# Kernel tuning notes

Hardware: AMD Instinct MI355X
Metric: run time of the kernel (lower is better)

The kernel has to match this reference:

```python
"""Two-layer hybrid decoder trunk with parallel head groups (Hymba-style).

Each layer runs one pre-RMSNorm mixer sub-layer. A single combined input
projection feeds two head groups that read the same normalised input:
  * GLA group  : 4 heads of gated linear attention (key dim 64, value dim 128),
                 low-rank data-dependent forget gate, chunked causal form.
  * RWKV group : 8 heads of RWKV-7 time mixing (head size 64) with data-dependent
                 decay and the generalised delta-rule vector-valued state update.
Each group's output is multiplied by a SiLU gate path of its width (taken from
the same input projection). The gated outputs are concatenated (512 + 512 =
1024 mixing width) and sent through one output projection, then a plain
residual add. A final RMSNorm closes the trunk.

Inputs:  x (BATCH, SEQ, D_MODEL) float32 plus per-layer parameters stacked on a
         leading DEPTH axis.
Output:  (BATCH, SEQ, D_MODEL).
"""
import jax, jax.numpy as jnp
from jax import lax
import numpy as np

D_MODEL = 1024
BATCH = 2
SEQ = 8192
DEPTH = 2

D_MIX = D_MODEL
NORM_EPS = 1e-6

GLA_HEADS = 4
GLA_DK = 64
GLA_DV = 128
GLA_KW = GLA_HEADS * GLA_DK
GLA_VW = GLA_HEADS * GLA_DV
GLA_GATE_RANK = 16
GLA_TAU = 16.0
GLA_CHUNK = 64

RWKV_HEAD = 64
RWKV_W = D_MIX - GLA_VW
RWKV_HEADS = RWKV_W // RWKV_HEAD
RWKV_DECAY_RANK = 64
RWKV_A_RANK = 64
RWKV_GN_EPS = 64e-5

GLA_SPLITS = (GLA_KW, GLA_KW, GLA_VW, GLA_GATE_RANK, GLA_VW)
RWKV_SHIFT_SPLITS = (RWKV_W, RWKV_W, RWKV_W, RWKV_DECAY_RANK, RWKV_A_RANK)
GLA_IN = sum(GLA_SPLITS)
RWKV_SHIFT_W = sum(RWKV_SHIFT_SPLITS)
RWKV_IN = RWKV_SHIFT_W + RWKV_W
IN_WIDTH = GLA_IN + RWKV_IN


def _split(t, sizes):
    idx = np.cumsum(np.array(sizes))[:-1].tolist()
    return jnp.split(t, idx, axis=-1)


def _rmsnorm(x, w):
    xf = x.astype(jnp.float32)
    y = xf * lax.rsqrt(jnp.mean(xf * xf, axis=-1, keepdims=True) + NORM_EPS)
    return (y * w.astype(jnp.float32)).astype(x.dtype)


def _gla_chunked(q, k, v, log_a):
    """Causal gated linear attention, chunked form.
    q, k, log_a: (B, T, H, DK) float32; v: (B, T, H, DV). Returns (B, T, H, DV).
    S_t = diag(a_t) S_{t-1} + k_t^T v_t ;  o_t = q_t S_t."""
    B, T, H, DK = q.shape
    DV = v.shape[-1]
    C = GLA_CHUNK
    N = T // C

    def to_chunks(t):
        return t.reshape(B, N, C, H, t.shape[-1]).transpose(1, 0, 3, 2, 4)

    qc, kc, vc, gc = to_chunks(q), to_chunks(k), to_chunks(v), to_chunks(log_a)
    b = jnp.cumsum(gc, axis=3)
    b_last = b[:, :, :, -1:, :]
    q_in = qc * jnp.exp(b)
    k_in = kc * jnp.exp(-b)
    k_st = kc * jnp.exp(b_last - b)
    causal = jnp.tril(jnp.ones((C, C), dtype=bool))
    scores = jnp.einsum('nbhid,nbhjd->nbhij', q_in, k_in)
    scores = jnp.where(causal, scores, 0.0)
    o_intra = jnp.einsum('nbhij,nbhjv->nbhiv', scores, vc)
    d_state = jnp.einsum('nbhjd,nbhjv->nbhdv', k_st, vc)
    chunk_decay = jnp.exp(b_last[:, :, :, 0, :])

    def step(S, inp):
        dS, dec = inp
        return S * dec[..., None] + dS, S

    S0 = jnp.zeros((B, H, DK, DV), jnp.float32)
    _, S_prev = lax.scan(step, S0, (d_state, chunk_decay))
    o_inter = jnp.einsum('nbhid,nbhdv->nbhiv', q_in, S_prev)
    o = o_intra + o_inter
    return o.transpose(1, 0, 3, 2, 4).reshape(B, T, H, DV)


def _rwkv7_scan(r, decay, k, v, kk, a):
    """RWKV-7 generalised delta rule. All inputs (B, T, H, N) float32.
    S_t = S_{t-1} (diag(w_t) - kk_t^T (a_t * kk_t)) + v_t^T k_t ;  y_t = S_t r_t.
    S is (value dim, key dim)."""
    B, T, H, N = r.shape

    def step(S, inp):
        r_t, w_t, k_t, v_t, kk_t, a_t = inp
        sa = jnp.einsum('bhvk,bhk->bhv', S, -kk_t)
        S = (S * w_t[:, :, None, :]
             + sa[..., None] * (kk_t * a_t)[:, :, None, :]
             + v_t[..., None] * k_t[:, :, None, :])
        y = jnp.einsum('bhvk,bhk->bhv', S, r_t)
        return S, y

    xs = tuple(t.transpose(1, 0, 2, 3) for t in (r, decay, k, v, kk, a))
    S0 = jnp.zeros((B, H, N, N), jnp.float32)
    _, y = lax.scan(step, S0, xs)
    return y.transpose(1, 0, 2, 3)


def _hybrid_layer(x, norm_w, w_in, gla_gate_up, gla_gate_bias, gla_norm_w,
                  rwkv_mu, rwkv_w0, rwkv_w_up, rwkv_a0, rwkv_a_up, rwkv_k_k,
                  rwkv_k_a, rwkv_r_k, rwkv_ln_w, rwkv_ln_b, w_out):
    B, T, _ = x.shape
    f32 = jnp.float32
    h = _rmsnorm(x, norm_w)
    u = (h @ w_in).astype(f32)
    gla_u, rwkv_u = u[..., :GLA_IN], u[..., GLA_IN:]

    gq, gk, gv, glr, gg = _split(gla_u, GLA_SPLITS)
    log_a = jax.nn.log_sigmoid(glr @ gla_gate_up.astype(f32) + gla_gate_bias.astype(f32)) / GLA_TAU
    q = gq.reshape(B, T, GLA_HEADS, GLA_DK) * (GLA_DK ** -0.5)
    k = gk.reshape(B, T, GLA_HEADS, GLA_DK)
    v = gv.reshape(B, T, GLA_HEADS, GLA_DV)
    o = _gla_chunked(q, k, v, log_a.reshape(B, T, GLA_HEADS, GLA_DK))
    o = o * lax.rsqrt(jnp.mean(o * o, axis=-1, keepdims=True) + NORM_EPS) * gla_norm_w.astype(f32)
    gla_out = o.reshape(B, T, GLA_VW) * jax.nn.silu(gg)

    shifted_cols = rwkv_u[..., :RWKV_SHIFT_W]
    rg = rwkv_u[..., RWKV_SHIFT_W:]
    prev = jnp.pad(shifted_cols, ((0, 0), (1, 0), (0, 0)))[:, :-1]
    mixed = shifted_cols + (prev - shifted_cols) * rwkv_mu.astype(f32)
    r, rk, rv, wl, al = _split(mixed, RWKV_SHIFT_SPLITS)
    w = -jax.nn.softplus(-(rwkv_w0.astype(f32) + jnp.tanh(wl) @ rwkv_w_up.astype(f32))) - 0.5
    decay = jnp.exp(-jnp.exp(w))
    a = jax.nn.sigmoid(rwkv_a0.astype(f32) + al @ rwkv_a_up.astype(f32))
    kk = (rk * rwkv_k_k.astype(f32)).reshape(B, T, RWKV_HEADS, RWKV_HEAD)
    kk = kk / jnp.maximum(jnp.linalg.norm(kk, axis=-1, keepdims=True), 1e-12)
    rk = rk * (1.0 + (a - 1.0) * rwkv_k_a.astype(f32))
    hs = (B, T, RWKV_HEADS, RWKV_HEAD)
    r_h, k_h, v_h = r.reshape(hs), rk.reshape(hs), rv.reshape(hs)
    y = _rwkv7_scan(r_h, decay.reshape(hs), k_h, v_h, kk, a.reshape(hs))
    mu = jnp.mean(y, axis=-1, keepdims=True)
    var = jnp.mean(jnp.square(y - mu), axis=-1, keepdims=True)
    y = ((y - mu) * lax.rsqrt(var + RWKV_GN_EPS)).reshape(B, T, RWKV_W)
    y = y * rwkv_ln_w.astype(f32) + rwkv_ln_b.astype(f32)
    bonus = jnp.sum(r_h * k_h * rwkv_r_k.astype(f32), axis=-1, keepdims=True) * v_h
    rwkv_out = (y + bonus.reshape(B, T, RWKV_W)) * jax.nn.silu(rg)

    merged = jnp.concatenate([gla_out, rwkv_out], axis=-1).astype(x.dtype)
    return x + merged @ w_out


def setup_inputs(seed: int = 0) -> dict:
    key = jax.random.key(seed)
    ks = jax.random.split(key, 20)
    n = jax.random.normal
    L = DEPTH
    return {
        "x": n(ks[0], (BATCH, SEQ, D_MODEL), jnp.float32),
        "norm_w": 1.0 + 0.05 * n(ks[1], (L, D_MODEL), jnp.float32),
        "w_in": n(ks[2], (L, D_MODEL, IN_WIDTH), jnp.float32) * D_MODEL ** -0.5,
        "gla_gate_up": n(ks[3], (L, GLA_GATE_RANK, GLA_KW), jnp.float32) * GLA_GATE_RANK ** -0.5,
        "gla_gate_bias": 0.1 * n(ks[4], (L, GLA_KW), jnp.float32),
        "gla_norm_w": 1.0 + 0.05 * n(ks[5], (L, GLA_DV), jnp.float32),
        "rwkv_mu": jax.random.uniform(ks[6], (L, RWKV_SHIFT_W), jnp.float32),
        "rwkv_w0": jax.random.uniform(ks[7], (L, RWKV_W), jnp.float32, -6.0, -1.0),
        "rwkv_w_up": 0.1 * n(ks[8], (L, RWKV_DECAY_RANK, RWKV_W), jnp.float32),
        "rwkv_a0": 0.1 * n(ks[9], (L, RWKV_W), jnp.float32),
        "rwkv_a_up": 0.1 * n(ks[10], (L, RWKV_A_RANK, RWKV_W), jnp.float32),
        "rwkv_k_k": 0.85 + 0.05 * n(ks[11], (L, RWKV_W), jnp.float32),
        "rwkv_k_a": 1.0 + 0.05 * n(ks[12], (L, RWKV_W), jnp.float32),
        "rwkv_r_k": 0.1 * n(ks[13], (L, RWKV_HEADS, RWKV_HEAD), jnp.float32),
        "rwkv_ln_w": 1.0 + 0.05 * n(ks[14], (L, RWKV_W), jnp.float32),
        "rwkv_ln_b": 0.02 * n(ks[15], (L, RWKV_W), jnp.float32),
        "w_out": n(ks[16], (L, D_MIX, D_MODEL), jnp.float32) * D_MIX ** -0.5,
        "final_norm_w": 1.0 + 0.05 * n(ks[17], (D_MODEL,), jnp.float32),
    }


def reference(x, norm_w, w_in, gla_gate_up, gla_gate_bias, gla_norm_w, rwkv_mu,
              rwkv_w0, rwkv_w_up, rwkv_a0, rwkv_a_up, rwkv_k_k, rwkv_k_a,
              rwkv_r_k, rwkv_ln_w, rwkv_ln_b, w_out, final_norm_w):
    for l in range(DEPTH):
        x = _hybrid_layer(x, norm_w[l], w_in[l], gla_gate_up[l], gla_gate_bias[l],
                          gla_norm_w[l], rwkv_mu[l], rwkv_w0[l], rwkv_w_up[l],
                          rwkv_a0[l], rwkv_a_up[l], rwkv_k_k[l], rwkv_k_a[l],
                          rwkv_r_k[l], rwkv_ln_w[l], rwkv_ln_b[l], w_out[l])
    return _rmsnorm(x, final_norm_w)
```

## Files before the change

### kernel.hip

```cpp
#include <hip/hip_runtime.h>
#include <hip/hip_cooperative_groups.h>
#include <cstdio>
#include <cstdint>
namespace cg = cooperative_groups;
namespace pg8 {
#define PG8_LAS __attribute__((address_space(3)))
typedef unsigned short bf16_t;
typedef short bf16x8 __attribute__((ext_vector_type(8)));
typedef float f32x4 __attribute__((ext_vector_type(4)));
typedef unsigned u32x4 __attribute__((ext_vector_type(4)));
constexpr int BM = 256, BK = 64, HALF = 128, HTB = HALF * BK * 2  , STAGE_BYTES = 8 * HTB, NXCD = 8, WGM = 8;

__host__ __device__ __forceinline__ int lds_byte(int r, int c) { const int st = (r >> 4) * 2 + (c >> 5), rr = r & 15, cc = c & 31, ob = rr * 64 + cc * 2; return st * 1024 + (ob ^ (((ob >> 9) & 1) << 5)); }
__host__ __device__ __forceinline__ void stage_rc(int b, int& R, int& C) { const int st = b / 1024, sb = b % 1024, swz = sb ^ (((sb >> 9) & 1) << 5); R = (st >> 1) * 16 + swz / 64; C = (st & 1) * 32 + (swz % 64) / 2; }
__host__ __device__ __forceinline__ int perm32(int rho) { const int n = rho >> 4, i = rho & 15; return 8 * (i >> 2) + 4 * n + (i & 3); }

struct Unit { int pm, pn; };
struct Gemm { const bf16_t* A; const bf16_t* Bt; int M, N, K; };

struct StaticOrder {
    int nM, nN, nwg, G, c;
    __host__ __device__ void init(int M, int N, int G_, int c_) { nM = M / BM; nN = N / BM; nwg = nM * nN; G = G_; c = c_; }
    __host__ __device__ bool next(int i, Unit& u) const {
        const long L = (long)i * G + c; if (L >= nwg) return false;
// ... 166 lines not shown
struct EpiResid {
    static constexpr bool PERM = false, AFTER_DRAIN = false;
    const float* base; float* out; int ldc;
    __device__ __forceinline__ void operator()(const f32x4 (&acc)[2][2][4][2], const Unit& u, int wr, int wc, int fr, int fq) const {
        const int col0 = u.pn * BM + wc * 32 + 4 * fq;
#pragma unroll
        for (int ai = 0; ai < 2; ++ai)
#pragma unroll
            for (int m = 0; m < 4; ++m) { const size_t off = (size_t)(u.pm * BM + ai * HALF + wr * 64 + m * 16 + fr) * ldc + col0;
#pragma unroll
                for (int bj = 0; bj < 2; ++bj)
#pragma unroll
                    for (int n = 0; n < 2; ++n) { const f32x4 b = *(const f32x4*)(base + off + bj * HALF + n * 16); *(f32x4*)(out + off + bj * HALF + n * 16) = b + acc[ai][bj][m][n]; } }
    }
};
struct EpiRmsRes {
    static constexpr bool PERM = false, AFTER_DRAIN = true;
    const float* base; float* out; bf16_t* xn; const float* w; float* slots; unsigned* cnt; int ldc; int mode;
    __device__ __forceinline__ void fused(f32x4 (&acc)[2][2][4][2], const Unit& u, int wr, int wc, int fr, int fq, PG8_LAS unsigned char* lds, int wid, int lane) const {
        const int col0 = u.pn * BM + wc * 32 + 4 * fq;
        PG8_LAS float* P = (PG8_LAS float*)lds; PG8_LAS float* S = (PG8_LAS float*)(lds + 4096);
#pragma unroll
        for (int ai = 0; ai < 2; ++ai)
#pragma unroll
            for (int m = 0; m < 4; ++m) { const size_t off = (size_t)(u.pm * BM + ai * HALF + wr * 64 + m * 16 + fr) * ldc + col0; float s = 0.f;
#pragma unroll
                for (int bj = 0; bj < 2; ++bj)
#pragma unroll
                    for (int n = 0; n < 2; ++n) { const f32x4 v = acc[ai][bj][m][n] + *(const f32x4*)(base + off + bj * HALF + n * 16); acc[ai][bj][m][n] = v; s += (v[0] * v[0] + v[1] * v[1]) + (v[2] * v[2] + v[3] * v[3]); }
                s += __shfl_xor(s, 16); s += __shfl_xor(s, 32);
// ... 28 lines not shown
                    for (int n = 0; n < 2; ++n) { const f32x4 v = acc[ai][bj][m][n]; const f32x4 nv = v * rs * wv[bj][n];
                        if (mode == 0) { *(f32x4*)(out + off + bj * HALF + n * 16) = v; typedef unsigned u32x2v __attribute__((ext_vector_type(2))); u32x2v pk; pk.x = cvt_pk_bf16(nv[0], nv[1]); pk.y = cvt_pk_bf16(nv[2], nv[3]);
                            *(u32x2v*)(xn + off + bj * HALF + n * 16) = pk; }
                        else *(f32x4*)(out + off + bj * HALF + n * 16) = nv; } }
    }
};
}
constexpr int NWAVES = 8, NTHR = 512;
constexpr int BATCH = 2, T = 8192, D = 1024, M = BATCH * T, MH = T;
constexpr int NIN = 3728, NPAD = 3840;
constexpr int C_GQ = 0, C_GK = 256, C_GV = 512, C_GLR = 1024, C_GG = 1040, C_R = 1552, C_K = 2064, C_V = 2576, C_WL = 3088, C_AL = 3152, C_RG = 3216;
constexpr size_t MiB = 1u << 20;
constexpr size_t WS_WIN = 1 * MiB, WIN_BYTES = (size_t)NPAD * D * 2;
constexpr size_t WS_WOUT = 16 * MiB, WOUT_BYTES = (size_t)D * D * 2;
constexpr size_t WS_XN = 20 * MiB;
constexpr size_t WS_U = 52 * MiB;
constexpr size_t WS_SLOTS = 220 * MiB;
constexpr size_t WS_END = 256 * MiB;
constexpr int LDS_BYTES = 147456;

typedef unsigned short bf16;
typedef unsigned v4u __attribute__((ext_vector_type(4)));
typedef float f32x4 __attribute__((ext_vector_type(4)));
#define LDS_WAIT() asm volatile("s_waitcnt lgkmcnt(0)" ::: "memory")
#define LBAR() do { asm volatile("s_waitcnt lgkmcnt(0)" ::: "memory"); __builtin_amdgcn_s_barrier(); asm volatile("" ::: "memory"); } while (0)
__device__ __forceinline__ float bf2f(unsigned h) { return __uint_as_float(h << 16); }
__device__ __forceinline__ unsigned f2bf(float f) { unsigned u = __float_as_uint(f); return (u + 0x7fffu + ((u >> 16) & 1u)) >> 16; }
typedef __bf16 bf16x2_t __attribute__((ext_vector_type(2)));
typedef float f32x2_t __attribute__((ext_vector_type(2)));
__device__ __forceinline__ unsigned pk2(float lo, float hi) { const f32x2_t v = {lo, hi}; const bf16x2_t b = __builtin_convertvector(v, bf16x2_t); return __builtin_bit_cast(unsigned, b); }
__device__ __forceinline__ float wave_sum(float v) {
#pragma unroll
    for (int o = 1; o < 64; o <<= 1) v += __shfl_xor(v, o);
    return v;
// ... 61 lines not shown
    const f32x4* xr = (const f32x4*)xrow + lane; const f32x4* wr = (const f32x4*)w + lane;
    f32x4 v[4]; float s = 0.f;
#pragma unroll
    for (int j = 0; j < 4; ++j) { v[j] = xr[64 * j]; s += (v[j].x * v[j].x + v[j].y * v[j].y) + (v[j].z * v[j].z + v[j].w * v[j].w); }
    const float rs = rsqrtf(wave_sum(s) * (1.f / D) + 1e-6f);
#pragma unroll
    for (int j = 0; j < 4; ++j) { const f32x4 ww = wr[64 * j]; f32x4 o = v[j] * rs * ww;
        if (of32) ((f32x4*)of32 + lane)[64 * j] = o;
        else ((unsigned long long*)obf + lane)[64 * j] = (unsigned long long)pk2(o.x, o.y) | ((unsigned long long)pk2(o.z, o.w) << 32); }
}

constexpr int PITCH = 72, FP = 68, TP = 20;
constexpr int OFF_TW = 0, OFF_AL = 9216, OFF_ARK = 18432, OFF_XA = 27648, OFF_XW = 45056, OFF_AT = 63488, OFF_RT = 72704, OFF_BH = 81920, OFF_KH = 91136,
              OFF_BBT = 100352, OFF_KBT = 109568, OFF_VT = 118784, OFF_TII = 128000, OFF_TOT = 133120, OFF_BC = 135168;
constexpr int OFF_AAK = OFF_TW, OFF_ARB = OFF_AL, OFF_AAB = OFF_XA, OFF_XT = OFF_XW;
constexpr size_t WS_MC = 112 * MiB, WS_NC = 120 * MiB, WS_PP = 136 * MiB, WS_Y0 = 144 * MiB, WS_S0 = 160 * MiB, WS_DEC = 168 * MiB, WS_BON2 = 169 * MiB, WS_UPT = 170 * MiB;
constexpr int NUNIT = 1024;

__device__ __forceinline__ f32x4 mma2s(const bf16* Ab, int ak, const bf16* Bb, int bk, int g, f32x4 acc) {
    acc = __builtin_amdgcn_mfma_f32_16x16x32_bf16(*(const bf16x8*)(Ab + ((g ^ ak) << 3)), *(const bf16x8*)(Bb + ((g ^ bk) << 3)), acc, 0, 0, 0);
    acc = __builtin_amdgcn_mfma_f32_16x16x32_bf16(*(const bf16x8*)(Ab + (((g + 4) ^ ak) << 3)), *(const bf16x8*)(Bb + (((g + 4) ^ bk) << 3)), acc, 0, 0, 0);
    return acc;
}
#define SWK(row) (((row) >> 3) & 7)
#define SWC(row, t) ((row) * PITCH + ((((t) >> 3) ^ SWK(row)) << 3) + ((t) & 7))
__device__ __forceinline__ f32x4 mma2(const bf16* Arow, const bf16* Brow, f32x4 acc) {
    acc = __builtin_amdgcn_mfma_f32_16x16x32_bf16(*(const bf16x8*)(Arow), *(const bf16x8*)(Brow), acc, 0, 0, 0);
    acc = __builtin_amdgcn_mfma_f32_16x16x32_bf16(*(const bf16x8*)(Arow + 32), *(const bf16x8*)(Brow + 32), acc, 0, 0, 0);
    return acc;
}

__device__ __forceinline__ void r1_phase(CArgs& a, int l, unsigned char* L, int tid0) {
    asm volatile("" : "+v"(tid0));
    const int wave = __builtin_amdgcn_readfirstlane(tid0 >> 6);
    const bf16* U = (const bf16*)(a.ws + WS_U);
    bf16* TW = (bf16*)(L + OFF_TW); bf16* ALm = (bf16*)(L + OFF_AL); bf16* ARK = (bf16*)(L + OFF_ARK); bf16* AAK = (bf16*)(L + OFF_AAK); bf16* ARB = (bf16*)(L + OFF_ARB);
    float* XA = (float*)(L + OFF_XA); float* XW = (float*)(L + OFF_XW); float* AAB = (float*)(L + OFF_AAB); bf16* XT = (bf16*)(L + OFF_XT);
    bf16* AT = (bf16*)(L + OFF_AT); bf16* RT = (bf16*)(L + OFF_RT); bf16* BH = (bf16*)(L + OFF_BH); bf16* KH = (bf16*)(L + OFF_KH);
    bf16* BBT = (bf16*)(L + OFF_BBT); bf16* KBT = (bf16*)(L + OFF_KBT); bf16* VT = (bf16*)(L + OFF_VT);
    float* TII = (float*)(L + OFF_TII); float* TOT = (float*)(L + OFF_TOT); float* BC = (float*)(L + OFF_BC);
    const bf16* UPT = (const bf16*)(a.ws + WS_UPT) + (size_t)l * 2 * 512 * 64;
    const float* mu = a.in[6] + l * 1664;
    float* WTS = (float*)(L + 135424);
    int hl = -1;
    v4u Pc0, Pc1, Pp0, Pp1, Lrc, Lkc, Lvc, Lrp, Lkp, Lvp; bf16x8 wfa0, wfa1;
#define R1_ISSUE(u_) do { const int lr_ = 64 * ((u_) >> 3) + (tid >> 3); const bf16* ub_ = U + (size_t)lr_ * NPAD; const bf16* up_ = ub_ + C_WL + 16 * (tid & 7); const bf16* uq_ = ub_ + 64 * ((u_) & 7) + 8 * (tid & 7); \
        Pc0 = *(const v4u*)up_; Pc1 = *(const v4u*)(up_ + 8); Lrc = *(const v4u*)(uq_ + C_R); Lkc = *(const v4u*)(uq_ + C_K); Lvc = *(const v4u*)(uq_ + C_V); \
        Pp0 = (v4u){0u, 0u, 0u, 0u}; Pp1 = Pp0; Lrp = Pp0; Lkp = Pp0; Lvp = Pp0; \
        if (lr_ > 0) { Pp0 = *(const v4u*)(up_ - NPAD); Pp1 = *(const v4u*)(up_ - NPAD + 8); Lrp = *(const v4u*)(uq_ + C_R - NPAD); Lkp = *(const v4u*)(uq_ + C_K - NPAD); Lvp = *(const v4u*)(uq_ + C_V - NPAD); } } while (0)
#pragma unroll 1
    for (int unit = blockIdx.x; unit < NUNIT; unit += gridDim.x) {
        int tid = tid0; asm volatile("" : "+v"(tid));
        const int lane = tid & 63, g = lane >> 4, c16 = lane & 15;
        const int ch = unit >> 3, h = unit & 7;
        if (h != hl) { hl = h; LBAR();
            if (tid < 64) { const int c = l * 512 + 64 * h + tid; WTS[tid] = a.in[7][c]; WTS[64 + tid] = a.in[9][c]; WTS[128 + tid] = a.in[11][c]; WTS[192 + tid] = a.in[12][c]; WTS[256 + tid] = a.in[13][c];
                WTS[320 + tid] = mu[64 * h + tid]; WTS[384 + tid] = mu[512 + 64 * h + tid]; WTS[448 + tid] = mu[1024 + 64 * h + tid]; }
            else if (tid < 192) WTS[512 + tid - 64] = mu[1536 + tid - 64];
// ... 44 lines not shown
            for (int i = 0; i < 8; ++i) { const float kn = kk[i] * inv; al[i] = -kn; be[i] = av[i] * kn; XW[t * FP + d0 + i] = lw[i]; }
            if (dg == 0) ((float*)(a.ws + WS_BON2))[lr * 8 + h] = bon;
        }
        LBAR();
        {
            const int d = tid & 63, tb = tid >> 6; float p[8]; float run = 0.f;
#pragma unroll
            for (int i = 0; i < 8; ++i) { run += XW[(8 * tb + i) * FP + d]; p[i] = run; }
            TOT[tb * 64 + d] = run;
            LBAR();
            float off = 0.f;
#pragma unroll
            for (int j = 0; j < 8; ++j) off += (j < tb) ? TOT[j * 64 + d] : 0.f;
#pragma unroll
            for (int i = 0; i < 8; ++i) XW[(8 * tb + i) * FP + d] = off + p[i];
            if (tb == 7) BC[d] = off + run;
        }
        LBAR();
        {
            float at[8], rt[8], bh[8], kh[8];
#pragma unroll
            for (int i = 0; i < 8; ++i) { const float b = XW[t * FP + d0 + i], bc = BC[d0 + i];
                const float eb = __expf(b), enb = __expf(-b), ebp = __expf(b - lw[i]), ebc = __expf(bc - b);
                at[i] = al[i] * ebp; rt[i] = r[i] * eb; bh[i] = be[i] * enb; kh[i] = kq[i] * enb;
                BBT[SWC(d0 + i, t)] = (bf16)f2bf(be[i] * ebc); KBT[SWC(d0 + i, t)] = (bf16)f2bf(kq[i] * ebc); VT[SWC(d0 + i, t)] = (bf16)f2bf(v[i]); }
            *(v4u*)(AT + t * PITCH + d0) = pack8(at); *(v4u*)(RT + t * PITCH + d0) = pack8(rt); *(v4u*)(BH + t * PITCH + d0) = pack8(bh); *(v4u*)(KH + t * PITCH + d0) = pack8(kh);
        }
        asm volatile("" ::: "memory");
        if (unit + (int)gridDim.x < NUNIT) R1_ISSUE(unit + (int)gridDim.x);
        LBAR();
        {
            const int q = wave >> 1, mh = wave & 1;
            const bf16* As = (q < 2) ? AT : RT; const bf16* Bs = (q & 1) ? KH : BH;
#pragma unroll
            for (int t2 = 0; t2 < 2; ++t2) { const int tt = 2 * mh + t2; const int tcol = 16 * tt + c16;
#pragma unroll
                for (int jt = 0; jt < 4; ++jt) {
                    f32x4 acc = {0.f, 0.f, 0.f, 0.f};
// ... 45 lines not shown
            bf16* MCg = (bf16*)(a.ws + WS_MC) + (size_t)unit * 4096; float* NCg = (float*)(a.ws + WS_NC) + (size_t)unit * 4096;
            bf16* PPg = (bf16*)(a.ws + WS_PP) + (size_t)unit * 4096; bf16* Y0g = (bf16*)(a.ws + WS_Y0) + (size_t)unit * 4096;
#pragma unroll
            for (int t2 = 0; t2 < 2; ++t2) { const int ti = 2 * hh + t2;
#pragma unroll
                for (int tj = 0; tj < 4; ++tj) { f32x4 acc = {0.f, 0.f, 0.f, 0.f}; const int cc = 16 * tj + c16, rr = 16 * ti + 4 * g;
                    if (q == 0) { acc = mma2s(XT + (16 * ti + c16) * PITCH, 0, BBT + cc * PITCH, SWK(cc), g, acc); *(v2u*)(MCg + cc * 64 + (ti >> 1) * 32 + g * 8 + (ti & 1) * 4) = pack4(acc); }
                    else if (q == 1) { const int ar = 16 * ti + c16; acc = mma2s(BBT + ar * PITCH, SWK(ar), XT + (64 + cc) * PITCH, 0, g, acc); acc = mma2s(KBT + ar * PITCH, SWK(ar), VT + cc * PITCH, SWK(cc), g, acc);
                        *(f32x4*)(NCg + cc * 64 + rr) = acc; }
                    else if (q == 2) { acc = mma2(XT + (16 * ti + c16) * PITCH + 8 * g, ARB + cc * PITCH + 8 * g, acc);
                        const v2u rv = *(const v2u*)(RT + cc * PITCH + rr); acc[0] += bf2f(rv.x & 0xffffu); acc[1] += bf2f(rv.x >> 16); acc[2] += bf2f(rv.y & 0xffffu); acc[3] += bf2f(rv.y >> 16);
                        *(v2u*)(PPg + cc * 64 + rr) = pack4(acc); }
                    else { acc = mma2(XT + (64 + 16 * ti + c16) * PITCH + 8 * g, ARB + cc * PITCH + 8 * g, acc); { const int ar = 16 * ti + c16; acc = mma2s(VT + ar * PITCH, SWK(ar), ARK + cc * PITCH, 0, g, acc); }
                        *(v2u*)(Y0g + cc * 64 + rr) = pack4(acc); }
                } }
            if (tid < 64) ((float*)(a.ws + WS_DEC))[unit * 64 + tid] = __expf(BC[tid]);
        }
        LBAR();
    }
}

#define LAS3 __attribute__((address_space(3)))
constexpr int R2_SLOT = 12544, R2_NS = 10, R2_FLAGS = R2_SLOT * R2_NS;
__device__ __forceinline__ void r2_scan(CArgs& a, int chain, unsigned char* L, int tid) {
    asm volatile("" : "+v"(tid));
    const int lane = tid & 63, wave = __builtin_amdgcn_readfirstlane(tid >> 6);
    const int h = chain >> 2, e0 = 16 * (chain & 3), g = lane >> 4, c16 = lane & 15;
    volatile LAS3 unsigned* flg = (volatile LAS3 unsigned*)(LAS3 unsigned char*)(L + R2_FLAGS);
    if (tid < 32) flg[tid] = 0u;
    if (tid >= 64 && tid < 64 + R2_NS) *(volatile LAS3 unsigned*)(LAS3 unsigned char*)(L + (tid - 64) * R2_SLOT + 12288 + 252) = 0xffffffffu;
    __syncthreads();
// ... 55 lines not shown
                    for (int mt = 0; mt < 4; ++mt) acc[mt] = __builtin_amdgcn_mfma_f32_16x16x32_bf16(__builtin_bit_cast(bf16x8, A[k & 1][mt][0]), B0, Nn[k & 1][mt] + S[mt] * Dd[k & 1][mt], 0, 0, 0);
#pragma unroll
                    for (int mt = 0; mt < 4; ++mt) S[mt] = __builtin_amdgcn_mfma_f32_16x16x32_bf16(__builtin_bit_cast(bf16x8, A[k & 1][mt][1]), B1, acc[mt], 0, 0, 0);
                    asm volatile("s_waitcnt lgkmcnt(0)" ::: "memory");
                } }
        }
#undef R2_WAITS
#undef R2_MARKS
#undef R2_READS
#define R2_READ 0
#undef R2_READ
    }
    __syncthreads();
}

__device__ __forceinline__ void r3_phase(CArgs& a, int l, int hb, int gw, int NGW, int lane) {
    asm volatile("" : "+v"(lane));
    const int g = lane >> 4, c16 = lane & 15;
    const bf16* U = (const bf16*)(a.ws + WS_U); const bf16* PP = (const bf16*)(a.ws + WS_PP); const bf16* S0 = (const bf16*)(a.ws + WS_S0); const bf16* Y0 = (const bf16*)(a.ws + WS_Y0);
    const float* BON = (const float*)(a.ws + WS_BON2); bf16* MG = (bf16*)(a.ws + WS_XN) + (size_t)hb * MH * D;
    const float* mu_v = a.in[6] + l * 1664 + 1024; const float* lnw = a.in[14] + l * 512; const float* lnb = a.in[15] + l * 512;
    const int erow = 16 * (c16 >> 2) + (c16 & 3);
#pragma unroll 1
    for (int task = gw; task < NUNIT * 4; task += NGW) {
        const int unit = task >> 2, mt = task & 3, ch = unit >> 3, h = unit & 7; const size_t ub = (size_t)unit * 4096;
        const int lr = 64 * ch + 16 * mt + c16; const bf16* urow = U + (size_t)lr * NPAD + 64 * h + 16 * g;
        float vc[16], vp[16], rgf[16];
        unpack8(*(const v4u*)(urow + C_V), vc); unpack8(*(const v4u*)(urow + C_V + 8), vc + 8); unpack8(*(const v4u*)(urow + C_RG), rgf); unpack8(*(const v4u*)(urow + C_RG + 8), rgf + 8);
        if (lr > 0) { unpack8(*(const v4u*)(urow + C_V - NPAD), vp); unpack8(*(const v4u*)(urow + C_V + 8 - NPAD), vp + 8); }
        else {
#pragma unroll
            for (int i = 0; i < 16; ++i) vp[i] = 0.f; }
        const float bon = BON[lr * 8 + h];
        const bf16* pr = PP + ub + (16 * mt + c16) * 64 + 8 * g;
// ... 15 lines not shown
        for (int et = 0; et < 4; ++et) { const f32x4 dd = Y[et] - mean; q += (dd.x * dd.x + dd.y * dd.y) + (dd.z * dd.z + dd.w * dd.w); }
        q += __shfl_xor(q, 16); q += __shfl_xor(q, 32);
        const float rstd = rsqrtf(q * (1.f / 64.f) + 64e-5f);
        const int cc = 64 * h + 16 * g; float o[16];
#pragma unroll
        for (int et = 0; et < 4; ++et) {
            const f32x4 w4 = *(const f32x4*)(lnw + cc + 4 * et), b4 = *(const f32x4*)(lnb + cc + 4 * et), m4 = *(const f32x4*)(mu_v + cc + 4 * et);
#pragma unroll
            for (int j = 0; j < 4; ++j) { const int i = 4 * et + j; const float vv = vc[i] + (vp[i] - vc[i]) * m4[j]; const float yn = (Y[et][j] - mean) * rstd * w4[j] + b4[j];
                o[i] = (yn + bon * vv) * rgf[i] * sigm(rgf[i]); } }
        bf16* op = MG + (size_t)lr * D + 512 + cc; *(v4u*)op = pack8(o); *(v4u*)(op + 8) = pack8(o + 8);
    }
}

constexpr int OFF_GQI = 17408, OFF_GKI = 26624, OFF_GKST = 35840, OFF_GVT = 45056, OFF_GSC = 63488, OFF_GTOT = 72704, OFF_GBC = 74752;
constexpr size_t WS_QI = 171 * MiB, WS_OI = 175 * MiB, WS_DS = 191 * MiB, WS_GDEC = 207 * MiB, WS_SP = 208 * MiB;
constexpr int NGUNIT = 512;

__device__ __forceinline__ void g1_phase(CArgs& a, int l, unsigned char* L, int tid0) {
    asm volatile("" : "+v"(tid0));
    const int wave = __builtin_amdgcn_readfirstlane(tid0 >> 6);
    const bf16* U = (const bf16*)(a.ws + WS_U);
    float* XW = (float*)L; bf16* QI = (bf16*)(L + OFF_GQI); bf16* KI = (bf16*)(L + OFF_GKI); bf16* KST = (bf16*)(L + OFF_GKST); bf16* VT = (bf16*)(L + OFF_GVT); bf16* SC = (bf16*)(L + OFF_GSC);
    float* TOT = (float*)(L + OFF_GTOT); float* BC = (float*)(L + OFF_GBC);
    float* GW = (float*)(L + OFF_GBC + 256);
    int hl = -1;
    v4u Gl0, Gl1, Gq, Gk, Gv0, Gv1;
#define G1_ISSUE(u_) do { const int lr_ = 64 * ((u_) >> 2) + (tid >> 3), h_ = (u_) & 3, dg_ = tid & 7; const bf16* ur_ = U + (size_t)lr_ * NPAD; \
        Gl0 = *(const v4u*)(ur_ + C_GLR); Gl1 = *(const v4u*)(ur_ + C_GLR + 8); Gq = *(const v4u*)(ur_ + C_GQ + 64 * h_ + 8 * dg_); Gk = *(const v4u*)(ur_ + C_GK + 64 * h_ + 8 * dg_); \
        Gv0 = *(const v4u*)(ur_ + C_GV + 128 * h_ + 16 * dg_); Gv1 = *(const v4u*)(ur_ + C_GV + 128 * h_ + 16 * dg_ + 8); } while (0)
#pragma unroll 1
    for (int unit = blockIdx.x; unit < NGUNIT; unit += gridDim.x) {
        int tid = tid0; asm volatile("" : "+v"(tid));
        const int lane = tid & 63, g = lane >> 4, c16 = lane & 15;
        const int ch = unit >> 2, h = unit & 3;
        if (h != hl) { hl = h; LBAR();
            for (int i = tid; i < 16 * 64; i += NTHR) GW[i] = a.in[3][l * 16 * 256 + (i >> 6) * 256 + 64 * h + (i & 63)];
            if (tid < 64) GW[1024 + tid] = a.in[4][l * 256 + 64 * h + tid];
            LBAR(); }
        const int t = tid >> 3, dg = tid & 7, d0 = 8 * dg, lr = 64 * ch + t, hc = 64 * h + d0;
        if (unit == (int)blockIdx.x) G1_ISSUE(unit);
        float q[8], k[8];
        {
            float glr[16]; unpack8(Gl0, glr); unpack8(Gl1, glr + 8);
            float x[8]; const float* gb = GW + 1024 + d0; const float* gu = GW + d0;
#pragma unroll
            for (int i = 0; i < 8; ++i) x[i] = gb[i];
#pragma unroll
            for (int r = 0; r < 16; ++r) { const f32x4 u0 = *(const f32x4*)(gu + r * 64), u1 = *(const f32x4*)(gu + r * 64 + 4);
                x[0] += glr[r] * u0.x; x[1] += glr[r] * u0.y; x[2] += glr[r] * u0.z; x[3] += glr[r] * u0.w; x[4] += glr[r] * u1.x; x[5] += glr[r] * u1.y; x[6] += glr[r] * u1.z; x[7] += glr[r] * u1.w; }
#pragma unroll
            for (int i = 0; i < 8; ++i) XW[t * FP + d0 + i] = (fminf(x[i], 0.f) - __logf(1.f + __expf(-fabsf(x[i])))) * (1.f / 16.f);
            unpack8(Gq, q); unpack8(Gk, k);
            float vv[16]; const int e0 = 16 * dg; unpack8(Gv0, vv); unpack8(Gv1, vv + 8);
            asm volatile("" ::: "memory");
            if (unit + (int)gridDim.x < NGUNIT) G1_ISSUE(unit + (int)gridDim.x);
#pragma unroll
            for (int i = 0; i < 16; ++i) VT[SWC(e0 + i, t)] = (bf16)f2bf(vv[i]);
        }
        LBAR();
        {
            const int d = tid & 63, tb = tid >> 6; float p[8]; float run = 0.f;
#pragma unroll
            for (int i = 0; i < 8; ++i) { run += XW[(8 * tb + i) * FP + d]; p[i] = run; }
            TOT[tb * 64 + d] = run;
            LBAR();
            float off = 0.f;
#pragma unroll
            for (int j = 0; j < 8; ++j) off += (j < tb) ? TOT[j * 64 + d] : 0.f;
#pragma unroll
            for (int i = 0; i < 8; ++i) XW[(8 * tb + i) * FP + d] = off + p[i];
// ... 25 lines not shown
                *(v2u*)(DSg + (16 * et + c16) * 64 + 16 * dt + 4 * g) = pack4(acc); }
            if (tid < 64) ((float*)(a.ws + WS_GDEC))[unit * 64 + tid] = __expf(BC[tid]);
        }
        LBAR();
        {
            bf16* OIg = (bf16*)(a.ws + WS_OI) + (size_t)unit * 8192;
#pragma unroll
            for (int i = 0; i < 4; ++i) { const int tile = wave * 4 + i, tt = tile & 3, et = tile >> 2; f32x4 acc = {0.f, 0.f, 0.f, 0.f};
                { const int ar = 16 * et + c16; acc = mma2s(VT + ar * PITCH, SWK(ar), SC + (16 * tt + c16) * PITCH, 0, g, acc); }
                *(v2u*)(OIg + (16 * tt + c16) * 128 + 16 * et + 4 * g) = pack4(acc); }
        }
        LBAR();
    }
}

__device__ __forceinline__ void g2_scan(CArgs& a, int gid) {
    asm volatile("" : "+v"(gid));
    const int h = gid >> 13, ed = gid & 8191, d = gid & 63;
    const bf16* DS = (const bf16*)(a.ws + WS_DS); const float* GD = (const float*)(a.ws + WS_GDEC); bf16* SP = (bf16*)(a.ws + WS_SP);
    float S = 0.f;
#pragma unroll 1
    for (int cb = 0; cb < 128; cb += 16) {
        float ds[16], dc[16];
#pragma unroll
        for (int i = 0; i < 16; ++i) { const size_t unit = (size_t)(cb + i) * 4 + h; ds[i] = bf2f(DS[unit * 8192 + ed]); dc[i] = GD[unit * 64 + d]; }
#pragma unroll
        for (int i = 0; i < 16; ++i) { const size_t unit = (size_t)(cb + i) * 4 + h; SP[unit * 8192 + ed] = (bf16)f2bf(S); S = S * dc[i] + ds[i]; }
    }
}

__device__ __forceinline__ void g3_phase(CArgs& a, int l, int hb, int gw, int NGW, int lane) {
    asm volatile("" : "+v"(lane));
    const int g = lane >> 4, c16 = lane & 15;
    const bf16* U = (const bf16*)(a.ws + WS_U); const bf16* QI = (const bf16*)(a.ws + WS_QI); const bf16* SP = (const bf16*)(a.ws + WS_SP); const bf16* OI = (const bf16*)(a.ws + WS_OI);
    bf16* MG = (bf16*)(a.ws + WS_XN) + (size_t)hb * MH * D; const float* gnw = a.in[5] + l * 128;
    const int erow = 32 * (c16 >> 2) + (c16 & 3);
#pragma unroll 1
    for (int task = gw; task < NGUNIT * 4; task += NGW) {
        const int unit = task >> 2, mt = task & 3, ch = unit >> 2, h = unit & 3;
        const int lr = 64 * ch + 16 * mt + c16; const bf16* urow = U + (size_t)lr * NPAD + C_GG + 128 * h + 32 * g;
        const v4u gg0 = *(const v4u*)urow, gg1 = *(const v4u*)(urow + 8), gg2 = *(const v4u*)(urow + 16), gg3 = *(const v4u*)(urow + 24);
        const bf16* qr = QI + (size_t)unit * 4096 + (16 * mt + c16) * 64 + 8 * g;
        const bf16x8 B0 = *(const bf16x8*)qr, B1 = *(const bf16x8*)(qr + 32);
        f32x4 O[8]; float ss = 0.f; bf16x8 SA[8][2];
#pragma unroll
        for (int et = 0; et < 8; ++et) { const bf16* sr = SP + (size_t)unit * 8192 + (erow + 4 * et) * 64 + 8 * g; SA[et][0] = *(const bf16x8*)sr; SA[et][1] = *(const bf16x8*)(sr + 32); }
        const bf16* oip = OI + (size_t)unit * 8192 + (16 * mt + c16) * 128 + 32 * g; const v4u oi0 = *(const v4u*)oip, oi1 = *(const v4u*)(oip + 8), oi2 = *(const v4u*)(oip + 16), oi3 = *(const v4u*)(oip + 24);
        asm volatile("" ::: "memory");
        { float of[32]; unpack8(oi0, of); unpack8(oi1, of + 8); unpack8(oi2, of + 16); unpack8(oi3, of + 24);
// ... 102 lines not shown
            transpose_tiles(a.in[2] + (size_t)l * D * NIN, D, NIN, NPAD, (bf16*)(a.ws + WS_WIN + l * WIN_BYTES), scr, (int)blockIdx.x, G, T_IN, tid);
            transpose_tiles(a.in[16] + (size_t)l * D * D, D, D, D, (bf16*)(a.ws + WS_WOUT + l * WOUT_BYTES), scr, (int)blockIdx.x, G, T_OUT, tid);
        }
        for (int m = 2 * gw; m < M; m += 2 * NGW) rms_row2(a.in[0] + (size_t)m * D, a.in[0] + (size_t)(m + 1) * D, a.in[1], XN + (size_t)m * D, XN + (size_t)(m + 1) * D, lane);
        {
            bf16* UPT = (bf16*)(a.ws + WS_UPT);
            for (int e = blockIdx.x * NTHR + tid; e < 2 * 2 * 512 * 64; e += G * NTHR) { const int r = e & 63, c = (e >> 6) & 511, q = (e >> 15) & 1, ll = e >> 16;
                UPT[e] = (bf16)f2bf((q ? a.in[10] : a.in[8])[(size_t)ll * 64 * 512 + r * 512 + c]); }
        }
    }
    if (AA.ws == nullptr) grid.sync();
    xcd_barrier(xbar);
    for (int l = 0; l < 2; ++l) {
        for (int hb = 0; hb < 2; ++hb) {
            {
                CArgs& a = AA; bf16* XN = (bf16*)(a.ws + WS_XN); bf16* U = (bf16*)(a.ws + WS_U);
                pg8::Gemm g{XN + (size_t)hb * MH * D, (const bf16*)(a.ws + WS_WIN + l * WIN_BYTES), MH, NPAD, D}; pg8::StaticOrder S; S.init(MH, NPAD, G, (int)blockIdx.x);
                pg8::EpiBf16<0> E{U, NPAD, nullptr, 0, 0, 1.f};
                pg8::gemm_phase<pg8::EpiBf16<0>, pg8::StaticOrder, true, true>((PG8_LAS unsigned char*)lds, g, S, E);
            }
            xcd_barrier(xbar);
            r1_phase(AA, l, lds, tid);
            g1_phase(AA, l, lds, tid);
            xcd_barrier(xbar);
            if (blockIdx.x < 32) r2_scan(AA, blockIdx.x, lds, tid);
            else if (blockIdx.x < 96) g2_scan(AA, (blockIdx.x - 32) * NTHR + tid);
            xcd_barrier(xbar);
            r3_phase(AA, l, hb, gw, NGW, lane);
            g3_phase(AA, l, hb, gw, NGW, lane);
            xcd_barrier(xbar);
        }
        {
            CArgs& a = AA; bf16* XN = (bf16*)(a.ws + WS_XN);
            pg8::Gemm g{XN, (const bf16*)(a.ws + WS_WOUT + l * WOUT_BYTES), M, D, D}; pg8::StaticOrder S; S.init(M, D, G, (int)blockIdx.x);
            pg8::EpiRmsRes E{l == 0 ? a.in[0] : a.out, a.out, XN, l == 0 ? a.in[1] + D : a.in[17], (float*)(a.ws + WS_SLOTS) + (size_t)l * M * 4, (unsigned*)(a.ws + 16384) + l * 64 * 64, D, l};
            pg8::gemm_phase<pg8::EpiRmsRes, pg8::StaticOrder, false, true>((PG8_LAS unsigned char*)lds, g, S, E);
        }
        if (l == 0) xcd_barrier(xbar);
    }
}

extern "C" void kernel_launch(void* const* d_in, const int* in_sizes, int n_in, void* d_out, int out_size, void* d_ws, size_t ws_size, hipStream_t stream) {
    static int grid = 0;
    if (grid == 0) {
        if (n_in != 18 || out_size != M * D || ws_size < WS_END) { fprintf(stderr, "kernel_launch: unexpected shapes n_in %d out %d ws %zu\n", n_in, out_size, ws_size); grid = -1; return; }
// ... 17 lines not shown
```

Measured before the change: 975.0 us.

## Overlap second half-batch input GEMM with scan phase and drop barrier

Adds a range-limited tile order so that during the scan phase of the first half-batch, the blocks not running scans compute part of the second half-batch's input projection into a separate U buffer. The remaining tiles are computed afterwards, and the barrier after the first half-batch's output phase is removed because the two halves now use different U buffers. The GLA state scan is rewritten to be wave-cooperative, with vectorised loads, double-buffered prefetch and LDS staging of decay factors. It also caches the exponential of the chunk-end cumulative decay and replaces one exp with a reciprocal. The workspace layout is reshuffled to fit the second U buffer, which risks overlap bugs and adds more barrier-sensitive scheduling.

```diff
diff --git a/kernel.hip b/kernel.hip
--- a/kernel.hip
+++ b/kernel.hip
@@ -204,6 +204,18 @@
                     for (int n = 0; n < 2; ++n) { const f32x4 b = *(const f32x4*)(base + off + bj * HALF + n * 16); *(f32x4*)(out + off + bj * HALF + n * 16) = b + acc[ai][bj][m][n]; } }
     }
 };
+struct RangeOrder {
+    int nM, nN, nwg, G, c, first, last;
+    __host__ __device__ void init(int M, int N, int G_, int c_, int first_, int count_) { nM = M / BM; nN = N / BM; nwg = nM * nN; G = G_; c = c_; first = first_; last = first_ + count_; }
+    __host__ __device__ bool next(int i, Unit& u) const {
+        const long L = (long)first + (long)i * G + c; if (c < 0 || L >= last || L >= nwg) return false;
+        int wgid = (int)L; { const int q = nwg / NXCD, r = nwg % NXCD, xcd = wgid % NXCD, off = wgid / NXCD; wgid = (xcd < r ? xcd * (q + 1) : r * (q + 1) + (xcd - r) * q) + off; }
+        const int nig = WGM * nN, gid = wgid / nig, fm = gid * WGM, gsz = (nM - fm) < WGM ? (nM - fm) : WGM;
+        u.pm = fm + ((wgid % nig) % gsz); u.pn = (wgid % nig) / gsz; return true;
+    }
+    __device__ __forceinline__ void a_ready(const Unit&) const {}
+    __device__ __forceinline__ void done(const Unit&) const {}
+};
 struct EpiRmsRes {
     static constexpr bool PERM = false, AFTER_DRAIN = true;
     const float* base; float* out; bf16_t* xn; const float* w; float* slots; unsigned* cnt; int ldc; int mode;
@@ -262,10 +274,11 @@
 constexpr size_t WS_WIN = 1 * MiB, WIN_BYTES = (size_t)NPAD * D * 2;
 constexpr size_t WS_WOUT = 16 * MiB, WOUT_BYTES = (size_t)D * D * 2;
 constexpr size_t WS_XN = 20 * MiB;
-constexpr size_t WS_U = 52 * MiB;
-constexpr size_t WS_SLOTS = 220 * MiB;
-constexpr size_t WS_END = 256 * MiB;
+constexpr size_t WS_U = 52 * MiB, WS_U1 = 193 * MiB, U_STRIDE = WS_U1 - WS_U;
+constexpr size_t WS_SLOTS = 192 * MiB;
+constexpr size_t WS_END = 254 * MiB;
 constexpr int LDS_BYTES = 147456;
+constexpr int EARLY_TILES = 224;
 
 typedef unsigned short bf16;
 typedef unsigned v4u __attribute__((ext_vector_type(4)));
@@ -357,7 +370,7 @@
 constexpr int OFF_TW = 0, OFF_AL = 9216, OFF_ARK = 18432, OFF_XA = 27648, OFF_XW = 45056, OFF_AT = 63488, OFF_RT = 72704, OFF_BH = 81920, OFF_KH = 91136,
               OFF_BBT = 100352, OFF_KBT = 109568, OFF_VT = 118784, OFF_TII = 128000, OFF_TOT = 133120, OFF_BC = 135168;
 constexpr int OFF_AAK = OFF_TW, OFF_ARB = OFF_AL, OFF_AAB = OFF_XA, OFF_XT = OFF_XW;
-constexpr size_t WS_MC = 112 * MiB, WS_NC = 120 * MiB, WS_PP = 136 * MiB, WS_Y0 = 144 * MiB, WS_S0 = 160 * MiB, WS_DEC = 168 * MiB, WS_BON2 = 169 * MiB, WS_UPT = 170 * MiB;
+constexpr size_t WS_MC = 112 * MiB, WS_NC = 120 * MiB, WS_PP = 136 * MiB, WS_Y0 = 144 * MiB, WS_S0 = 152 * MiB, WS_DEC = 160 * MiB, WS_BON2 = 161 * MiB, WS_UPT = 162 * MiB;
 constexpr int NUNIT = 1024;
 
 __device__ __forceinline__ f32x4 mma2s(const bf16* Ab, int ak, const bf16* Bb, int bk, int g, f32x4 acc) {
@@ -373,10 +386,10 @@
     return acc;
 }
 
-__device__ __forceinline__ void r1_phase(CArgs& a, int l, unsigned char* L, int tid0) {
+__device__ __forceinline__ void r1_phase(CArgs& a, size_t uo, int l, unsigned char* L, int tid0) {
     asm volatile("" : "+v"(tid0));
     const int wave = __builtin_amdgcn_readfirstlane(tid0 >> 6);
-    const bf16* U = (const bf16*)(a.ws + WS_U);
+    const bf16* U = (const bf16*)(a.ws + WS_U + uo);
     bf16* TW = (bf16*)(L + OFF_TW); bf16* ALm = (bf16*)(L + OFF_AL); bf16* ARK = (bf16*)(L + OFF_ARK); bf16* AAK = (bf16*)(L + OFF_AAK); bf16* ARB = (bf16*)(L + OFF_ARB);
     float* XA = (float*)(L + OFF_XA); float* XW = (float*)(L + OFF_XW); float* AAB = (float*)(L + OFF_AAB); bf16* XT = (bf16*)(L + OFF_XT);
     bf16* AT = (bf16*)(L + OFF_AT); bf16* RT = (bf16*)(L + OFF_RT); bf16* BH = (bf16*)(L + OFF_BH); bf16* KH = (bf16*)(L + OFF_KH);
@@ -384,7 +397,7 @@
     float* TII = (float*)(L + OFF_TII); float* TOT = (float*)(L + OFF_TOT); float* BC = (float*)(L + OFF_BC);
     const bf16* UPT = (const bf16*)(a.ws + WS_UPT) + (size_t)l * 2 * 512 * 64;
     const float* mu = a.in[6] + l * 1664;
-    float* WTS = (float*)(L + 135424);
+    float* WTS = (float*)(L + 135680);
     int hl = -1;
     v4u Pc0, Pc1, Pp0, Pp1, Lrc, Lkc, Lvc, Lrp, Lkp, Lvp; bf16x8 wfa0, wfa1;
 #define R1_ISSUE(u_) do { const int lr_ = 64 * ((u_) >> 3) + (tid >> 3); const bf16* ub_ = U + (size_t)lr_ * NPAD; const bf16* up_ = ub_ + C_WL + 16 * (tid & 7); const bf16* uq_ = ub_ + 64 * ((u_) & 7) + 8 * (tid & 7); \
@@ -459,14 +472,14 @@
             for (int j = 0; j < 8; ++j) off += (j < tb) ? TOT[j * 64 + d] : 0.f;
 #pragma unroll
             for (int i = 0; i < 8; ++i) XW[(8 * tb + i) * FP + d] = off + p[i];
-            if (tb == 7) BC[d] = off + run;
+            if (tb == 7) { BC[d] = off + run; BC[64 + d] = __expf(off + run); }
         }
         LBAR();
         {
             float at[8], rt[8], bh[8], kh[8];
 #pragma unroll
-            for (int i = 0; i < 8; ++i) { const float b = XW[t * FP + d0 + i], bc = BC[d0 + i];
-                const float eb = __expf(b), enb = __expf(-b), ebp = __expf(b - lw[i]), ebc = __expf(bc - b);
+            for (int i = 0; i < 8; ++i) { const float b = XW[t * FP + d0 + i];
+                const float eb = __expf(b), enb = __builtin_amdgcn_rcpf(eb), ebp = __expf(b - lw[i]), ebc = BC[64 + d0 + i] * enb;
                 at[i] = al[i] * ebp; rt[i] = r[i] * eb; bh[i] = be[i] * enb; kh[i] = kq[i] * enb;
                 BBT[SWC(d0 + i, t)] = (bf16)f2bf(be[i] * ebc); KBT[SWC(d0 + i, t)] = (bf16)f2bf(kq[i] * ebc); VT[SWC(d0 + i, t)] = (bf16)f2bf(v[i]); }
             *(v4u*)(AT + t * PITCH + d0) = pack8(at); *(v4u*)(RT + t * PITCH + d0) = pack8(rt); *(v4u*)(BH + t * PITCH + d0) = pack8(bh); *(v4u*)(KH + t * PITCH + d0) = pack8(kh);
@@ -542,7 +555,7 @@
                     else { acc = mma2(XT + (64 + 16 * ti + c16) * PITCH + 8 * g, ARB + cc * PITCH + 8 * g, acc); { const int ar = 16 * ti + c16; acc = mma2s(VT + ar * PITCH, SWK(ar), ARK + cc * PITCH, 0, g, acc); }
                         *(v2u*)(Y0g + cc * 64 + rr) = pack4(acc); }
                 } }
-            if (tid < 64) ((float*)(a.ws + WS_DEC))[unit * 64 + tid] = __expf(BC[tid]);
+            if (tid < 64) ((float*)(a.ws + WS_DEC))[unit * 64 + tid] = BC[64 + tid];
         }
         LBAR();
     }
@@ -628,10 +641,10 @@
     __syncthreads();
 }
 
-__device__ __forceinline__ void r3_phase(CArgs& a, int l, int hb, int gw, int NGW, int lane) {
+__device__ __forceinline__ void r3_phase(CArgs& a, size_t uo, int l, int hb, int gw, int NGW, int lane) {
     asm volatile("" : "+v"(lane));
     const int g = lane >> 4, c16 = lane & 15;
-    const bf16* U = (const bf16*)(a.ws + WS_U); const bf16* PP = (const bf16*)(a.ws + WS_PP); const bf16* S0 = (const bf16*)(a.ws + WS_S0); const bf16* Y0 = (const bf16*)(a.ws + WS_Y0);
+    const bf16* U = (const bf16*)(a.ws + WS_U + uo); const bf16* PP = (const bf16*)(a.ws + WS_PP); const bf16* S0 = (const bf16*)(a.ws + WS_S0); const bf16* Y0 = (const bf16*)(a.ws + WS_Y0);
     const float* BON = (const float*)(a.ws + WS_BON2); bf16* MG = (bf16*)(a.ws + WS_XN) + (size_t)hb * MH * D;
     const float* mu_v = a.in[6] + l * 1664 + 1024; const float* lnw = a.in[14] + l * 512; const float* lnb = a.in[15] + l * 512;
     const int erow = 16 * (c16 >> 2) + (c16 & 3);
@@ -677,13 +690,13 @@
 }
 
 constexpr int OFF_GQI = 17408, OFF_GKI = 26624, OFF_GKST = 35840, OFF_GVT = 45056, OFF_GSC = 63488, OFF_GTOT = 72704, OFF_GBC = 74752;
-constexpr size_t WS_QI = 171 * MiB, WS_OI = 175 * MiB, WS_DS = 191 * MiB, WS_GDEC = 207 * MiB, WS_SP = 208 * MiB;
+constexpr size_t WS_QI = 163 * MiB, WS_OI = 167 * MiB, WS_DS = 175 * MiB, WS_GDEC = 183 * MiB, WS_SP = 184 * MiB;
 constexpr int NGUNIT = 512;
 
-__device__ __forceinline__ void g1_phase(CArgs& a, int l, unsigned char* L, int tid0) {
+__device__ __forceinline__ void g1_phase(CArgs& a, size_t uo, int l, unsigned char* L, int tid0, int ufirst, int ustride) {
     asm volatile("" : "+v"(tid0));
     const int wave = __builtin_amdgcn_readfirstlane(tid0 >> 6);
-    const bf16* U = (const bf16*)(a.ws + WS_U);
+    const bf16* U = (const bf16*)(a.ws + WS_U + uo);
     float* XW = (float*)L; bf16* QI = (bf16*)(L + OFF_GQI); bf16* KI = (bf16*)(L + OFF_GKI); bf16* KST = (bf16*)(L + OFF_GKST); bf16* VT = (bf16*)(L + OFF_GVT); bf16* SC = (bf16*)(L + OFF_GSC);
     float* TOT = (float*)(L + OFF_GTOT); float* BC = (float*)(L + OFF_GBC);
     float* GW = (float*)(L + OFF_GBC + 256);
@@ -693,7 +706,7 @@
         Gl0 = *(const v4u*)(ur_ + C_GLR); Gl1 = *(const v4u*)(ur_ + C_GLR + 8); Gq = *(const v4u*)(ur_ + C_GQ + 64 * h_ + 8 * dg_); Gk = *(const v4u*)(ur_ + C_GK + 64 * h_ + 8 * dg_); \
         Gv0 = *(const v4u*)(ur_ + C_GV + 128 * h_ + 16 * dg_); Gv1 = *(const v4u*)(ur_ + C_GV + 128 * h_ + 16 * dg_ + 8); } while (0)
 #pragma unroll 1
-    for (int unit = blockIdx.x; unit < NGUNIT; unit += gridDim.x) {
+    for (int unit = ufirst; unit < NGUNIT; unit += ustride) {
         int tid = tid0; asm volatile("" : "+v"(tid));
         const int lane = tid & 63, g = lane >> 4, c16 = lane & 15;
         const int ch = unit >> 2, h = unit & 3;
@@ -702,7 +715,7 @@
             if (tid < 64) GW[1024 + tid] = a.in[4][l * 256 + 64 * h + tid];
             LBAR(); }
         const int t = tid >> 3, dg = tid & 7, d0 = 8 * dg, lr = 64 * ch + t, hc = 64 * h + d0;
-        if (unit == (int)blockIdx.x) G1_ISSUE(unit);
+        if (unit == ufirst) G1_ISSUE(unit);
         float q[8], k[8];
         {
             float glr[16]; unpack8(Gl0, glr); unpack8(Gl1, glr + 8);
@@ -717,7 +730,7 @@
             unpack8(Gq, q); unpack8(Gk, k);
             float vv[16]; const int e0 = 16 * dg; unpack8(Gv0, vv); unpack8(Gv1, vv + 8);
             asm volatile("" ::: "memory");
-            if (unit + (int)gridDim.x < NGUNIT) G1_ISSUE(unit + (int)gridDim.x);
+            if (unit + ustride < NGUNIT) G1_ISSUE(unit + ustride);
 #pragma unroll
             for (int i = 0; i < 16; ++i) VT[SWC(e0 + i, t)] = (bf16)f2bf(vv[i]);
         }
@@ -773,25 +786,43 @@
     }
 }
 
-__device__ __forceinline__ void g2_scan(CArgs& a, int gid) {
-    asm volatile("" : "+v"(gid));
-    const int h = gid >> 13, ed = gid & 8191, d = gid & 63;
-    const bf16* DS = (const bf16*)(a.ws + WS_DS); const float* GD = (const float*)(a.ws + WS_GDEC); bf16* SP = (bf16*)(a.ws + WS_SP);
-    float S = 0.f;
+__device__ __forceinline__ void g2_scan(CArgs& a, int wg, unsigned char* L, int tid) {
+    asm volatile("" : "+v"(tid));
+    const int h = wg >> 2, e = 32 * (wg & 3) + (tid >> 4), dq = tid & 15;
+    const bf16* DS = (const bf16*)(a.ws + WS_DS) + (size_t)h * 8192 + e * 64 + 4 * dq; const float* GD = (const float*)(a.ws + WS_GDEC) + (size_t)(((tid >> 4) & 15) * 4 + h) * 64 + 4 * dq;
+    bf16* SP = (bf16*)(a.ws + WS_SP) + (size_t)h * 8192 + e * 64 + 4 * dq;
+    float* DCL = (float*)L;
+    v2u dsb[2][16]; f32x4 dcr;
+    f32x4 S = {0.f, 0.f, 0.f, 0.f};
+#pragma unroll
+    for (int i = 0; i < 16; ++i) dsb[0][i] = *(const v2u*)(DS + (size_t)i * (4 * 8192));
+    dcr = *(const f32x4*)GD;
+    if (tid < 256) *(f32x4*)(DCL + (tid >> 4) * 64 + 4 * dq) = dcr;
 #pragma unroll 1
-    for (int cb = 0; cb < 128; cb += 16) {
-        float ds[16], dc[16];
-#pragma unroll
-        for (int i = 0; i < 16; ++i) { const size_t unit = (size_t)(cb + i) * 4 + h; ds[i] = bf2f(DS[unit * 8192 + ed]); dc[i] = GD[unit * 64 + d]; }
-#pragma unroll
-        for (int i = 0; i < 16; ++i) { const size_t unit = (size_t)(cb + i) * 4 + h; SP[unit * 8192 + ed] = (bf16)f2bf(S); S = S * dc[i] + ds[i]; }
-    }
-}
-
-__device__ __forceinline__ void g3_phase(CArgs& a, int l, int hb, int gw, int NGW, int lane) {
+    for (int b2 = 0; b2 < 8; b2 += 2) {
+#pragma unroll
+        for (int bb = 0; bb < 2; ++bb) { const int b = b2 + bb;
+            if (b + 1 < 8) {
+#pragma unroll
+                for (int i = 0; i < 16; ++i) dsb[(bb + 1) & 1][i] = *(const v2u*)(DS + (size_t)(16 * (b + 1) + i) * (4 * 8192));
+                dcr = *(const f32x4*)(GD + (size_t)(16 * (b + 1)) * (4 * 64)); }
+            LBAR();
+            const float* dcl = DCL + bb * 1024 + 4 * dq;
+#pragma unroll
+            for (int i = 0; i < 16; ++i) { const f32x4 dc = *(const f32x4*)(dcl + i * 64); const v2u w = dsb[bb][i];
+                *(v2u*)(SP + (size_t)(16 * b + i) * (4 * 8192)) = pack4(S);
+                const f32x4 dv = {bf2f(w.x & 0xffffu), bf2f(w.x >> 16), bf2f(w.y & 0xffffu), bf2f(w.y >> 16)};
+                S = S * dc + dv; }
+            if (b + 1 < 8 && tid < 256) *(f32x4*)(DCL + ((bb + 1) & 1) * 1024 + (tid >> 4) * 64 + 4 * dq) = dcr;
+        }
+    }
+    LBAR();
+}
+
+__device__ __forceinline__ void g3_phase(CArgs& a, size_t uo, int l, int hb, int gw, int NGW, int lane) {
     asm volatile("" : "+v"(lane));
     const int g = lane >> 4, c16 = lane & 15;
-    const bf16* U = (const bf16*)(a.ws + WS_U); const bf16* QI = (const bf16*)(a.ws + WS_QI); const bf16* SP = (const bf16*)(a.ws + WS_SP); const bf16* OI = (const bf16*)(a.ws + WS_OI);
+    const bf16* U = (const bf16*)(a.ws + WS_U + uo); const bf16* QI = (const bf16*)(a.ws + WS_QI); const bf16* SP = (const bf16*)(a.ws + WS_SP); const bf16* OI = (const bf16*)(a.ws + WS_OI);
     bf16* MG = (bf16*)(a.ws + WS_XN) + (size_t)hb * MH * D; const float* gnw = a.in[5] + l * 128;
     const int erow = 32 * (c16 >> 2) + (c16 & 3);
 #pragma unroll 1
@@ -924,21 +955,28 @@
     for (int l = 0; l < 2; ++l) {
         for (int hb = 0; hb < 2; ++hb) {
             {
-                CArgs& a = AA; bf16* XN = (bf16*)(a.ws + WS_XN); bf16* U = (bf16*)(a.ws + WS_U);
-                pg8::Gemm g{XN + (size_t)hb * MH * D, (const bf16*)(a.ws + WS_WIN + l * WIN_BYTES), MH, NPAD, D}; pg8::StaticOrder S; S.init(MH, NPAD, G, (int)blockIdx.x);
+                CArgs& a = AA; bf16* XN = (bf16*)(a.ws + WS_XN); bf16* U = (bf16*)(a.ws + WS_U + (size_t)hb * U_STRIDE);
+                pg8::Gemm g{XN + (size_t)hb * MH * D, (const bf16*)(a.ws + WS_WIN + l * WIN_BYTES), MH, NPAD, D}; pg8::RangeOrder S;
+                if (hb == 0) S.init(MH, NPAD, G, (int)blockIdx.x, 0, 480); else S.init(MH, NPAD, G, (int)blockIdx.x, EARLY_TILES, 480 - EARLY_TILES);
                 pg8::EpiBf16<0> E{U, NPAD, nullptr, 0, 0, 1.f};
-                pg8::gemm_phase<pg8::EpiBf16<0>, pg8::StaticOrder, true, true>((PG8_LAS unsigned char*)lds, g, S, E);
+                pg8::gemm_phase<pg8::EpiBf16<0>, pg8::RangeOrder, true, true>((PG8_LAS unsigned char*)lds, g, S, E);
             }
             xcd_barrier(xbar);
-            r1_phase(AA, l, lds, tid);
-            g1_phase(AA, l, lds, tid);
+            const size_t uo = (size_t)hb * U_STRIDE;
+            r1_phase(AA, uo, l, lds, tid);
+            g1_phase(AA, uo, l, lds, tid, (int)blockIdx.x, G);
             xcd_barrier(xbar);
             if (blockIdx.x < 32) r2_scan(AA, blockIdx.x, lds, tid);
-            else if (blockIdx.x < 96) g2_scan(AA, (blockIdx.x - 32) * NTHR + tid);
+            else { if (blockIdx.x < 48) g2_scan(AA, blockIdx.x - 32, lds, tid);
+                if (hb == 0) {
+                    CArgs& a = AA; bf16* XN = (bf16*)(a.ws + WS_XN); bf16* U1 = (bf16*)(a.ws + WS_U1);
+                    pg8::Gemm g{XN + (size_t)MH * D, (const bf16*)(a.ws + WS_WIN + l * WIN_BYTES), MH, NPAD, D}; pg8::RangeOrder S; S.init(MH, NPAD, G, (int)blockIdx.x - 32, 0, EARLY_TILES);
+                    pg8::EpiBf16<0> E{U1, NPAD, nullptr, 0, 0, 1.f};
+                    pg8::gemm_phase<pg8::EpiBf16<0>, pg8::RangeOrder, true, true>((PG8_LAS unsigned char*)lds, g, S, E); } }
             xcd_barrier(xbar);
-            r3_phase(AA, l, hb, gw, NGW, lane);
-            g3_phase(AA, l, hb, gw, NGW, lane);
-            xcd_barrier(xbar);
+            r3_phase(AA, uo, l, hb, gw, NGW, lane);
+            g3_phase(AA, uo, l, hb, gw, NGW, lane);
+            if (hb == 1) xcd_barrier(xbar);
         }
         {
             CArgs& a = AA; bf16* XN = (bf16*)(a.ws + WS_XN);
```

Result: faster. 941.3 us (-3.5%).
